# Optimization experiments

Hardware: AMD Instinct MI355X
Metric: run time of the kernel (lower is better)

The kernel has to match this reference:

```python
import jax, jax.numpy as jnp
from jax import lax

D_MODEL = 1024
BATCH = 32
SEQ = 2048
DEPTH = 4

CTX_LEN = 256
GRID_W = 64
N_EVEN = (DEPTH + 1) // 2
N_ODD = DEPTH // 2
RET_HEADS = 4
RET_DK = 128
RET_DV = 128
RET_CHUNK = 128
ATT_HEADS = 4
ATT_KV_HEADS = 2
ATT_HD = 128
Q_BLOCK = 128
ROPE_BASE = 10000.0
CM_WIDTH = 1024
CM_GROUPS = 8
CM_GROUP_DIM = CM_WIDTH // CM_GROUPS
CM_CHUNK = 128
FF_HIDDEN = 4 * D_MODEL
EPS = 1e-6
AB_SIZES = (RET_HEADS * RET_DK, RET_HEADS * RET_DK, RET_HEADS * RET_DV, RET_HEADS * RET_DV,
            ATT_HEADS * ATT_HD, ATT_KV_HEADS * ATT_HD, ATT_KV_HEADS * ATT_HD)
AB_IN_W = sum(AB_SIZES)
AB_OUT_W = RET_HEADS * RET_DV + ATT_HEADS * ATT_HD


def rms_norm(x, g):
    xf = x.astype(jnp.float32)
    y = xf * lax.rsqrt(jnp.mean(xf * xf, axis=-1, keepdims=True) + EPS)
    return (y * g.astype(jnp.float32)).astype(x.dtype)


def modulate(h, shift, scale):
    return h * (1.0 + scale) + shift


def grid_rope(L, hd):
    rows = L // GRID_W
    row = jnp.repeat(jnp.arange(rows, dtype=jnp.float32), GRID_W)
    col = jnp.tile(jnp.arange(GRID_W, dtype=jnp.float32), rows)
    n_freq = hd // 4
    inv = ROPE_BASE ** (-jnp.arange(n_freq, dtype=jnp.float32) / n_freq)
    ang = jnp.concatenate([row[:, None] * inv[None, :], col[:, None] * inv[None, :]], axis=-1)
    return jnp.cos(ang), jnp.sin(ang)


def apply_rope(x, cos, sin):
    half = x.shape[-1] // 2
    x1, x2 = x[..., :half], x[..., half:]
    cs, sn = cos[None, :, None, :], sin[None, :, None, :]
    out = jnp.concatenate([x1 * cs - x2 * sn, x1 * sn + x2 * cs], axis=-1)
    return out.astype(x.dtype)


def split_heads(t, n, d):
    return t.reshape(t.shape[0], t.shape[1], n, d)


def split_ab(p):
    out, start = [], 0
    for s in AB_SIZES:
        out.append(p[..., start:start + s])
        start += s
    return out


def retention_chunkwise(q, k, v, log_gamma, state0):
    B, L, H, dk = q.shape
    dv = v.shape[-1]
    C = RET_CHUNK
    N = L // C
    qc = q.reshape(B, N, C, H, dk)
    kc = k.reshape(B, N, C, H, dk)
    vc = v.reshape(B, N, C, H, dv)
    pos = jnp.arange(C, dtype=jnp.float32)
    rel = pos[:, None] - pos[None, :]
    decay = jnp.where((rel >= 0)[None], jnp.exp(jnp.maximum(rel, 0.0)[None] * log_gamma[:, None, None]), 0.0)
    scores = jnp.einsum('bnihd,bnjhd->bnhij', qc, kc) * decay
    intra = jnp.einsum('bnhij,bnjhe->bnihe', scores, vc)
    k_decay = jnp.exp((C - 1.0 - pos)[:, None] * log_gamma[None, :])
    q_decay = jnp.exp((pos + 1.0)[:, None] * log_gamma[None, :])
    chunk_decay = jnp.exp(C * log_gamma)[None, :, None, None]
    chunk_kv = jnp.einsum('bnjhd,jh,bnjhe->nbhde', kc, k_decay, vc)

    def step(state, kv_n):
        return chunk_decay * state + kv_n, state

    state_final, state_prev = lax.scan(step, state0, chunk_kv)
    cross = jnp.einsum('bnihd,nbhde->bnihe', qc, state_prev) * q_decay[None, None, :, :, None]
    return (intra + cross).reshape(B, L, H, dv), state_final


def retention_out(o, g):
    B, L, H, dv = o.shape
    of = o.astype(jnp.float32)
    mu = jnp.mean(of, axis=-1, keepdims=True)
    var = jnp.mean(jnp.square(of - mu), axis=-1, keepdims=True)
    y = ((of - mu) * lax.rsqrt(var + EPS)).reshape(B, L, H * dv)
    return y.astype(g.dtype) * jax.nn.silu(g)


def block_attention(q, k, v):
    B, Lq, H, hd = q.shape
    KV = k.shape[2]
    G = H // KV
    nb = Lq // Q_BLOCK
    scale = hd ** -0.5
    qb = q.reshape(B, nb, Q_BLOCK, KV, G, hd).transpose(1, 0, 2, 3, 4, 5)

    def one_block(qi):
        s = jnp.einsum('bqkgd,bskd->bkgqs', qi, k).astype(jnp.float32) * scale
        p = jax.nn.softmax(s, axis=-1)
        return jnp.einsum('bkgqs,bskd->bqkgd', p.astype(v.dtype), v)

    o = lax.map(one_block, qb)
    return o.transpose(1, 0, 2, 3, 4, 5).reshape(B, Lq, H * hd)


def mix_ab(h_lat, h_ctx, w_in, w_out, ret_decay, q_g, k_g):
    B, L, _ = h_lat.shape
    cos_r, sin_r = grid_rope(L, RET_DK)
    cos_a, sin_a = grid_rope(L, ATT_HD)
    lat = split_ab(h_lat @ w_in)
    ctx = split_ab(h_ctx @ w_in)
    flip = lambda t: jnp.flip(t, axis=1)
    rq_l = apply_rope(split_heads(lat[0], RET_HEADS, RET_DK), cos_r, sin_r)
    rk_l = apply_rope(split_heads(lat[1], RET_HEADS, RET_DK), cos_r, sin_r) * (RET_DK ** -0.5)
    rv_l = split_heads(lat[2], RET_HEADS, RET_DV)
    rq_c = split_heads(ctx[0], RET_HEADS, RET_DK)
    rk_c = split_heads(ctx[1], RET_HEADS, RET_DK) * (RET_DK ** -0.5)
    rv_c = split_heads(ctx[2], RET_HEADS, RET_DV)
    log_gamma = jax.nn.log_sigmoid(ret_decay.astype(jnp.float32))
    zero = jnp.zeros((B, RET_HEADS, RET_DK, RET_DV), jnp.float32)
    oc_f, st_f = retention_chunkwise(rq_c, rk_c, rv_c, log_gamma[0], zero)
    ol_f, _ = retention_chunkwise(rq_l, rk_l, rv_l, log_gamma[0], st_f)
    oc_b, st_b = retention_chunkwise(flip(rq_c), flip(rk_c), flip(rv_c), log_gamma[1], zero)
    ol_b, _ = retention_chunkwise(flip(rq_l), flip(rk_l), flip(rv_l), log_gamma[1], st_b)
    ret_l = retention_out(ol_f + flip(ol_b), lat[3])
    ret_c = retention_out(oc_f + flip(oc_b), ctx[3])
    aq_l = apply_rope(rms_norm(split_heads(lat[4], ATT_HEADS, ATT_HD), q_g), cos_a, sin_a)
    ak_l = apply_rope(rms_norm(split_heads(lat[5], ATT_KV_HEADS, ATT_HD), k_g), cos_a, sin_a)
    av_l = split_heads(lat[6], ATT_KV_HEADS, ATT_HD)
    aq_c = rms_norm(split_heads(ctx[4], ATT_HEADS, ATT_HD), q_g)
    ak_c = rms_norm(split_heads(ctx[5], ATT_KV_HEADS, ATT_HD), k_g)
    av_c = split_heads(ctx[6], ATT_KV_HEADS, ATT_HD)
    att_l = block_attention(aq_l, jnp.concatenate([ak_c, ak_l], axis=1), jnp.concatenate([av_c, av_l], axis=1))
    att_c = block_attention(aq_c, ak_c, av_c)
    out_l = jnp.concatenate([ret_l, att_l], axis=-1) @ w_out
    out_c = jnp.concatenate([ret_c, att_c], axis=-1) @ w_out
    return out_l, out_c


def mix_chunk_mlp(h, w_in, v_g, w_s, b_s, w_out):
    B, L, _ = h.shape
    z = jax.nn.gelu(h @ w_in)
    u, v = z[..., :CM_WIDTH], z[..., CM_WIDTH:]
    v = rms_norm(v, v_g)
    vc = v.reshape(B, L // CM_CHUNK, CM_CHUNK, CM_GROUPS, CM_GROUP_DIM)
    sv = jnp.einsum('gpq,bnqgd->bnpgd', w_s, vc) + b_s.T[None, None, :, :, None]
    return (u * sv.reshape(B, L, CM_WIDTH)) @ w_out


def sq_relu_mlp(h, w1, w2):
    return jnp.square(jax.nn.relu(h @ w1)) @ w2


def setup_inputs(seed: int = 0) -> dict:
    key = jax.random.key(seed)
    ks = jax.random.split(key, 24)
    f32 = jnp.float32

    def nrm(k, shape, scale):
        return jax.random.normal(k, shape, f32) * scale

    def gain(k, shape):
        return 1.0 + 0.01 * jax.random.normal(k, shape, f32)

    base = 1.0 - 2.0 ** (-5.0 - jnp.arange(RET_HEADS, dtype=f32))
    logit = jnp.log(base) - jnp.log1p(-base)
    ret_decay = logit[None, None, :] + 0.05 * jax.random.normal(ks[10], (N_EVEN, 2, RET_HEADS), f32)
    return {
        'x': nrm(ks[0], (BATCH, SEQ, D_MODEL), 1.0),
        'c': nrm(ks[1], (BATCH, D_MODEL), 1.0),
        'ctx': nrm(ks[2], (BATCH, CTX_LEN, D_MODEL), 1.0),
        'c_ctx': nrm(ks[3], (D_MODEL,), 1.0),
        'mod_w': nrm(ks[4], (DEPTH, D_MODEL, 6 * D_MODEL), D_MODEL ** -0.5),
        'mod_b': nrm(ks[5], (DEPTH, 6 * D_MODEL), 0.01),
        'norm1_g': gain(ks[6], (DEPTH, D_MODEL)),
        'norm2_g': gain(ks[7], (DEPTH, D_MODEL)),
        'ab_w_in': nrm(ks[8], (N_EVEN, D_MODEL, AB_IN_W), D_MODEL ** -0.5),
        'ab_w_out': nrm(ks[9], (N_EVEN, AB_OUT_W, D_MODEL), AB_OUT_W ** -0.5),
        'ret_decay': ret_decay,
        'att_q_norm_g': gain(ks[11], (N_EVEN, ATT_HD)),
        'att_k_norm_g': gain(ks[12], (N_EVEN, ATT_HD)),
        'cm_w_in': nrm(ks[13], (N_ODD, D_MODEL, 2 * CM_WIDTH), D_MODEL ** -0.5),
        'cm_v_norm_g': gain(ks[14], (N_ODD, CM_WIDTH)),
        'cm_w_s': nrm(ks[15], (N_ODD, CM_GROUPS, CM_CHUNK, CM_CHUNK), CM_CHUNK ** -0.5),
        'cm_b_s': gain(ks[16], (N_ODD, CM_GROUPS, CM_CHUNK)),
        'cm_w_out': nrm(ks[17], (N_ODD, CM_WIDTH, D_MODEL), CM_WIDTH ** -0.5),
        'ff_w1': nrm(ks[18], (DEPTH, D_MODEL, FF_HIDDEN), D_MODEL ** -0.5),
        'ff_w2': nrm(ks[19], (DEPTH, FF_HIDDEN, D_MODEL), FF_HIDDEN ** -0.5),
    }


def reference(x, c, ctx, c_ctx, mod_w, mod_b, norm1_g, norm2_g, ab_w_in, ab_w_out, ret_decay,
              att_q_norm_g, att_k_norm_g, cm_w_in, cm_v_norm_g, cm_w_s, cm_b_s, cm_w_out, ff_w1, ff_w2):
    silu_c = jax.nn.silu(c)
    silu_cc = jax.nn.silu(c_ctx)
    h_stream = ctx
    for l in range(DEPTH):
        last = l == DEPTH - 1
        is_even = l % 2 == 0
        i = l // 2
        mod_lat = (silu_c @ mod_w[l] + mod_b[l])[:, None, :]
        mod_ctx = silu_cc @ mod_w[l] + mod_b[l]
        sh1, sc1, g1, sh2, sc2, g2 = jnp.split(mod_lat, 6, axis=-1)
        csh1, csc1, cg1, csh2, csc2, cg2 = jnp.split(mod_ctx, 6, axis=-1)
        h_lat = modulate(rms_norm(x, norm1_g[l]), sh1, sc1)
        if is_even or not last:
            h_ctx = modulate(rms_norm(h_stream, norm1_g[l]), csh1, csc1)
        if is_even:
            o_lat, o_ctx = mix_ab(h_lat, h_ctx, ab_w_in[i], ab_w_out[i], ret_decay[i],
                                  att_q_norm_g[i], att_k_norm_g[i])
        else:
            o_lat = mix_chunk_mlp(h_lat, cm_w_in[i], cm_v_norm_g[i], cm_w_s[i], cm_b_s[i], cm_w_out[i])
            if not last:
                o_ctx = mix_chunk_mlp(h_ctx, cm_w_in[i], cm_v_norm_g[i], cm_w_s[i], cm_b_s[i], cm_w_out[i])
        x = x + g1 * o_lat
        x = x + g2 * sq_relu_mlp(modulate(rms_norm(x, norm2_g[l]), sh2, sc2), ff_w1[l], ff_w2[l])
        if not last:
            h_stream = h_stream + cg1 * o_ctx
            h_stream = h_stream + cg2 * sq_relu_mlp(modulate(rms_norm(h_stream, norm2_g[l]), csh2, csc2),
                                                     ff_w1[l], ff_w2[l])
    return x
```

## Files before the change

### kernel.hip

```cpp
#include <hip/hip_runtime.h>
#include <hip/hip_cooperative_groups.h>
#include <cstdio>
#include <cstdint>
namespace cg = cooperative_groups;

namespace pg8 {
#define PG8_LAS __attribute__((address_space(3)))
typedef unsigned short bf16_t;
typedef short bf16x8 __attribute__((ext_vector_type(8)));
typedef float f32x4 __attribute__((ext_vector_type(4)));
typedef unsigned u32x4 __attribute__((ext_vector_type(4)));
constexpr int BM = 256, BK = 64, HALF = 128, HTB = HALF * BK * 2, STAGE_BYTES = 8 * HTB, NXCD = 8, WGM = 8;

__host__ __device__ __forceinline__ int lds_byte(int r, int c) { const int st = (r >> 4) * 2 + (c >> 5), rr = r & 15, cc = c & 31, ob = rr * 64 + cc * 2; return st * 1024 + (ob ^ (((ob >> 9) & 1) << 5)); }
__host__ __device__ __forceinline__ void stage_rc(int b, int& R, int& C) { const int st = b / 1024, sb = b % 1024, swz = sb ^ (((sb >> 9) & 1) << 5); R = (st >> 1) * 16 + swz / 64; C = (st & 1) * 32 + (swz % 64) / 2; }
__host__ __device__ __forceinline__ int perm32(int rho) { const int n = rho >> 4, i = rho & 15; return 8 * (i >> 2) + 4 * n + (i & 3); }

struct Unit { int pm, pn; };
struct Gemm { const bf16_t* A; const bf16_t* Bt; int M, N, K; };

struct StaticOrder {
    int nM, nN, nwg, G, c;
    __host__ __device__ void init(int M, int N, int G_, int c_) { nM = M / BM; nN = N / BM; nwg = nM * nN; G = G_; c = c_; }
    __host__ __device__ bool next(int i, Unit& u) const {
        const long L = (long)i * G + c; if (L >= nwg) return false;
        int wgid = (int)L; { const int q = nwg / NXCD, r = nwg % NXCD, xcd = wgid % NXCD, off = wgid / NXCD; wgid = (xcd < r ? xcd * (q + 1) : r * (q + 1) + (xcd - r) * q) + off; }
        const int nig = WGM * nN, gid = wgid / nig, fm = gid * WGM, gsz = (nM - fm) < WGM ? (nM - fm) : WGM;
        u.pm = fm + ((wgid % nig) % gsz); u.pn = (wgid % nig) / gsz; return true;
    }
    __device__ __forceinline__ void a_ready(const Unit&) const {}
    __device__ __forceinline__ void done(const Unit&) const {}
};

__device__ __forceinline__ unsigned cvt_pk_bf16(float lo, float hi) { unsigned r; asm volatile("v_cvt_pk_bf16_f32 %0, %1, %2" : "=v"(r) : "v"(lo), "v"(hi)); return r; }
__device__ __forceinline__ float gelu_tanh(float x) {
    const float u = 0.7978845608f * (x + 0.044715f * x * x * x);
    const float e = __builtin_amdgcn_exp2f(-2.885390082f * u);
    return x * __builtin_amdgcn_rcpf(1.0f + e);
}
constexpr int RLAT_ROWS = 65536;
template <int ACT> struct EpiBf16 {
    static constexpr bool PERM = true, AFTER_DRAIN = false;
    bf16_t* O; int ldc; float* ssq;
    __device__ __forceinline__ void operator()(const f32x4 (&acc)[2][2][4][2], const Unit& u, int wr, int wc, int fr, int fq) const {
        const int row0 = u.pm * BM + wr * 64 + fr; const int col0 = u.pn * BM + wc * 32 + 8 * fq;
        const bool dossq = (ACT == 1) && (u.pn >= 4);
#pragma unroll
        for (int ai = 0; ai < 2; ++ai)
#pragma unroll
            for (int m = 0; m < 4; ++m) { bf16_t* rowp = O + (size_t)(row0 + ai * HALF + m * 16) * ldc + col0; float ss = 0.f;
#pragma unroll
                for (int bj = 0; bj < 2; ++bj) { f32x4 v0 = acc[ai][bj][m][0], v1 = acc[ai][bj][m][1];
                    if (ACT == 1) {
#pragma unroll
                        for (int e = 0; e < 4; ++e) { v0[e] = gelu_tanh(v0[e]); v1[e] = gelu_tanh(v1[e]); }
                        ss += (v0[0] * v0[0] + v0[1] * v0[1]) + (v0[2] * v0[2] + v0[3] * v0[3]) + (v1[0] * v1[0] + v1[1] * v1[1]) + (v1[2] * v1[2] + v1[3] * v1[3]);
                    }
                    if (ACT == 2) {
#pragma unroll
                        for (int e = 0; e < 4; ++e) { const float a = fmaxf(v0[e], 0.f), b = fmaxf(v1[e], 0.f); v0[e] = a * a; v1[e] = b * b; }
                    }
                    u32x4 w; w.x = cvt_pk_bf16(v0[0], v0[1]); w.y = cvt_pk_bf16(v0[2], v0[3]); w.z = cvt_pk_bf16(v1[0], v1[1]); w.w = cvt_pk_bf16(v1[2], v1[3]);
                    *(u32x4*)(rowp + bj * HALF) = w; }
                if (ACT == 1) { if (dossq) { ss += __shfl_xor(ss, 16); ss += __shfl_xor(ss, 32);
                    if (fq == 0) ssq[(size_t)(row0 + ai * HALF + m * 16) * 16 + (u.pn - 4) * 4 + wc] = ss; } }
            }
    }
};
struct EpiGate {
    static constexpr bool PERM = false, AFTER_DRAIN = false;
    const float* xin_lat; const float* xin_ctx; float* xout_lat; float* xout_ctx; const float* modg;
    __device__ __forceinline__ void operator()(const f32x4 (&acc)[2][2][4][2], const Unit& u, int wr, int wc, int fr, int fq) const {
        const bool lat = u.pm < 256; const int bidx = lat ? (u.pm >> 3) : 32;
        const float* xi = lat ? xin_lat + (size_t)u.pm * BM * 1024 : xin_ctx + (size_t)(u.pm - 256) * BM * 1024;
        float* xo = lat ? xout_lat + (size_t)u.pm * BM * 1024 : xout_ctx + (size_t)(u.pm - 256) * BM * 1024;
        const int col0 = u.pn * BM + wc * 32 + 4 * fq;
        const float* gp = modg + (size_t)bidx * 6144 + col0;
        f32x4 gv[2][2];
#pragma unroll
        for (int bj = 0; bj < 2; ++bj)
#pragma unroll
            for (int n = 0; n < 2; ++n) gv[bj][n] = *(const f32x4*)(gp + bj * HALF + n * 16);
#pragma unroll
        for (int ai = 0; ai < 2; ++ai)
#pragma unroll
            for (int m = 0; m < 4; ++m) { const size_t off = (size_t)(wr * 64 + fr + ai * HALF + m * 16) * 1024 + col0;
#pragma unroll
                for (int bj = 0; bj < 2; ++bj)
#pragma unroll
                    for (int n = 0; n < 2; ++n) { const f32x4 xv = *(const f32x4*)(xi + off + bj * HALF + n * 16);
                        *(f32x4*)(xo + off + bj * HALF + n * 16) = xv + gv[bj][n] * acc[ai][bj][m][n]; }
                if (m & 1) asm volatile("" ::: "memory"); }
    }
};

template <class Epi, class Sched, bool ALIGN_EPI = false, bool SP2 = false>
__device__ __forceinline__ void gemm_phase(PG8_LAS unsigned char* lds, const Gemm g, const Sched& S, const Epi& E) {
    int tid_ = threadIdx.x; asm volatile("" : "+v"(tid_));
    const int tid = tid_, wid = __builtin_amdgcn_readfirstlane(tid >> 6), lane = tid & 63, wr = wid >> 2, wc = wid & 3, fr = lane & 15, fq = lane >> 4;
    const int K = g.K, nt = K / BK;
    unsigned voffA[2], voffB[2];
#pragma unroll
    for (int i = 0; i < 2; ++i) { int R, C; stage_rc(tid * 16 + i * 8192, R, C); const int Rb = Epi::PERM ? ((R & ~31) + perm32(R & 31)) : R;
        voffA[i] = (unsigned)(R * K + C) * 2u; voffB[i] = (unsigned)(Rb * K + C) * 2u; }
    const size_t kstep = (size_t)(BK * 2);
    const size_t hstep = (size_t)HALF * K * 2;
    const size_t tstep = 2 * hstep;
    const unsigned ldsw = (unsigned)wid * 1024u;
    const int aoff = lds_byte(wr * 64 + fr, fq * 8), boff = lds_byte(wc * 32 + fr, fq * 8);
#define PG8_SA(b, h) (((b) * 2 + (h)) * HTB)
#define PG8_SB(b, h) ((4 + (b) * 2 + (h)) * HTB)
#define PG8_STAGE(bufoff, gbase, voff) do { _Pragma("unroll") for (int _i = 0; _i < 2; ++_i) \
        __builtin_amdgcn_global_load_lds((const unsigned*)((const char*)(gbase) + (voff)[_i]), (PG8_LAS unsigned*)(lds + (bufoff) + ldsw + _i * 8192), 16, 0, 0); } while (0)
#define PG8_LDA(dst, b, h) do { _Pragma("unroll") for (int m = 0; m < 4; ++m) _Pragma("unroll") for (int k = 0; k < 2; ++k) dst[m][k] = *(const PG8_LAS bf16x8*)(lds + PG8_SA(b, h) + aoff + m * 2048 + k * 1024); } while (0)
#define PG8_LDB(dst, b, h) do { _Pragma("unroll") for (int n = 0; n < 2; ++n) _Pragma("unroll") for (int k = 0; k < 2; ++k) dst[n][k] = *(const PG8_LAS bf16x8*)(lds + PG8_SB(b, h) + boff + n * 2048 + k * 1024); } while (0)
#define PG8_MMA(ai, bj, At, Bt) do { __builtin_amdgcn_s_setprio(1); _Pragma("unroll") for (int m = 0; m < 4; ++m) _Pragma("unroll") for (int n = 0; n < 2; ++n) _Pragma("unroll") for (int k = 0; k < 2; ++k) \
        acc[ai][bj][m][n] = __builtin_amdgcn_mfma_f32_16x16x32_bf16(Bt[n][k], At[m][k], acc[ai][bj][m][n], 0, 0, 0); __builtin_amdgcn_s_setprio(0); } while (0)
#define PG8_WAIT_V(n) asm volatile("s_waitcnt vmcnt(" #n ")" ::: "memory")
#define PG8_WAIT_L(n) asm volatile("s_waitcnt lgkmcnt(" #n ")" ::: "memory")
#define PG8_BAR __builtin_amdgcn_s_barrier()
#define PG8_SCHED __builtin_amdgcn_sched_barrier(0)
    Unit cur, nxt; int ui = 0;
    if (!S.next(0, cur)) return;
    f32x4 acc[2][2][4][2];
#pragma unroll
    for (int a = 0; a < 2; ++a)
#pragma unroll
        for (int b = 0; b < 2; ++b)
// ... 314 lines not shown
    float* MOD = (float*)(ws + WS_MOD);
#pragma unroll 1
    for (int pass = 0; pass < 2; ++pass) {
        const int j0 = pass * 17;
        for (int e = tid; e < 17 * 1024; e += 512) { const int jj = e >> 10, k = e & 1023, j = j0 + jj; float v = 0.f;
            if (j < 33) { const float cv = (j < 32) ? a.c[j * 1024 + k] : a.c_ctx[k]; v = cv / (1.0f + __expf(-cv)); }
            T[k * 20 + jj] = v; }
        __syncthreads();
        for (int item = blockIdx.x; item < 4 * 96; item += G) {
            const int l = item / 96, n0 = (item % 96) * 64;
            float acc[17];
#pragma unroll
            for (int jj = 0; jj < 17; ++jj) acc[jj] = 0.f;
            const float* wp = a.mod_w + ((size_t)l * 1024 + wave * 128) * 6144 + n0 + lane;
#pragma unroll 4
            for (int kk = 0; kk < 128; ++kk) { const float wv = wp[(size_t)kk * 6144]; const float* tp = T + (wave * 128 + kk) * 20;
                const f32x4 t0 = *(const f32x4*)(tp), t1 = *(const f32x4*)(tp + 4), t2 = *(const f32x4*)(tp + 8), t3 = *(const f32x4*)(tp + 12); const float t16 = tp[16];
                acc[0] += t0[0] * wv; acc[1] += t0[1] * wv; acc[2] += t0[2] * wv; acc[3] += t0[3] * wv;
                acc[4] += t1[0] * wv; acc[5] += t1[1] * wv; acc[6] += t1[2] * wv; acc[7] += t1[3] * wv;
                acc[8] += t2[0] * wv; acc[9] += t2[1] * wv; acc[10] += t2[2] * wv; acc[11] += t2[3] * wv;
                acc[12] += t3[0] * wv; acc[13] += t3[1] * wv; acc[14] += t3[2] * wv; acc[15] += t3[3] * wv; acc[16] += t16 * wv; }
#pragma unroll
            for (int jj = 0; jj < 17; ++jj) red[(jj * 8 + wave) * 64 + lane] = acc[jj];
            __syncthreads();
            for (int e = tid; e < 17 * 64; e += 512) { const int jj = e >> 6, ln = e & 63, j = j0 + jj; float s = 0.f;
#pragma unroll
                for (int w = 0; w < 8; ++w) s += red[(jj * 8 + w) * 64 + ln];
                if (j < 33) MOD[((size_t)l * 33 + j) * 6144 + n0 + ln] = s + a.mod_b[l * 6144 + n0 + ln]; }
            __syncthreads();
        }
        __syncthreads();
    }
}

__device__ __forceinline__ void norm_phase(const float* xlat, const float* xctx, const float* g, const float* modl, int which, bf16_t* XN, int Mrows, int ngw) {
    int tid_ = threadIdx.x; asm volatile("" : "+v"(tid_)); const int lane = tid_ & 63, gw = blockIdx.x * 8 + (tid_ >> 6);
    for (int r = gw; r < Mrows; r += ngw) {
        const float* src = r < RLAT ? xlat + (size_t)r * 1024 : xctx + (size_t)(r - RLAT) * 1024;
        const int bidx = r < RLAT ? (r >> 11) : 32;
        const float* mp = modl + (size_t)bidx * 6144 + which * 3072;
        f32x4 v[4]; float s = 0.f;
#pragma unroll
        for (int j = 0; j < 4; ++j) { v[j] = ((const f32x4*)src)[lane + 64 * j]; s += (v[j][0] * v[j][0] + v[j][1] * v[j][1]) + (v[j][2] * v[j][2] + v[j][3] * v[j][3]); }
        const float rinv = rsqrtf(wave_sum(s) * (1.0f / 1024.0f) + EPS);
        u32x2* o8 = (u32x2*)(XN + (size_t)r * 1024);
#pragma unroll
        for (int j = 0; j < 4; ++j) { const int c4 = lane + 64 * j; const f32x4 gv = ((const f32x4*)g)[c4], sh = ((const f32x4*)mp)[c4], sc = ((const f32x4*)(mp + 1024))[c4];
            const f32x4 y = (v[j] * rinv * gv) * (sc + 1.0f) + sh; u32x2 w; w.x = cvtpk(y[0], y[1]); w.y = cvtpk(y[2], y[3]); o8[c4] = w; }
    }
}

__device__ __forceinline__ void ropenorm_phase(bf16_t* P, const float* ropec, const float* ropes, const float* qg, const float* kg, int ngw) {
    int tid_ = threadIdx.x; asm volatile("" : "+v"(tid_)); const int lane = tid_ & 63, gw = blockIdx.x * 8 + (tid_ >> 6);
    const float qg1 = qg[lane], qg2 = qg[64 + lane], kg1 = kg[lane], kg2 = kg[64 + lane];
    for (int r = gw; r < RTOT; r += ngw) {
        bf16_t* prow = P + (size_t)r * NIN; const bool lat = r < RLAT; float cs = 1.f, sn = 0.f;
        if (lat) { const int t = r & 2047; cs = ropec[t * 64 + lane]; sn = ropes[t * 64 + lane]; }
        if (lat) {
#pragma unroll
            for (int h = 0; h < 4; ++h) { bf16_t* p = prow + h * 128 + lane; const float x1 = bf2f(p[0]), x2 = bf2f(p[64]); p[0] = (bf16_t)f2bf(x1 * cs - x2 * sn); p[64] = (bf16_t)f2bf(x1 * sn + x2 * cs); }
        }
#pragma unroll
        for (int h = 0; h < 4; ++h) { bf16_t* p = prow + 512 + h * 128 + lane; const float x1 = bf2f(p[0]) * 0.088388347648318440f, x2 = bf2f(p[64]) * 0.088388347648318440f;
            p[0] = (bf16_t)f2bf(x1 * cs - x2 * sn); p[64] = (bf16_t)f2bf(x1 * sn + x2 * cs); }
#pragma unroll
        for (int h = 0; h < 4; ++h) { bf16_t* p = prow + 2048 + h * 128 + lane; float x1 = bf2f(p[0]), x2 = bf2f(p[64]);
            const float rinv = rsqrtf(wave_sum(x1 * x1 + x2 * x2) * (1.0f / 128.0f) + EPS); x1 *= rinv * qg1; x2 *= rinv * qg2;
            p[0] = (bf16_t)f2bf(x1 * cs - x2 * sn); p[64] = (bf16_t)f2bf(x1 * sn + x2 * cs); }
#pragma unroll
        for (int h = 0; h < 2; ++h) { bf16_t* p = prow + 2560 + h * 128 + lane; float x1 = bf2f(p[0]), x2 = bf2f(p[64]);
            const float rinv = rsqrtf(wave_sum(x1 * x1 + x2 * x2) * (1.0f / 128.0f) + EPS); x1 *= rinv * kg1; x2 *= rinv * kg2;
            p[0] = (bf16_t)f2bf(x1 * cs - x2 * sn); p[64] = (bf16_t)f2bf(x1 * sn + x2 * cs); }
    }
}

__device__ __forceinline__ int chunk_rowbase(int b, int cid) { return cid < 2 ? RLAT + b * 256 + cid * 128 : b * 2048 + (cid - 2) * 128; }

__device__ __forceinline__ void ret_state_unit(const bf16_t* P, bf16_t* ST, int b, int h, int dir, float lg2, char* lds) {
    int tid_ = threadIdx.x; asm volatile("" : "+v"(tid_)); const int tid = tid_, wid = tid >> 6, lane = tid & 63, r32 = lane & 31, hi = lane >> 5;
    const int db = wid & 3, eh = wid >> 2;
    const int sr = tid >> 4, sc = (tid & 15) * 8;
    char* Kt = lds; char* Vt = lds + 32768;
    const int vbA = (int)(uintptr_t)Kt + v_rd_base(lane) + db * 512;
    const int vbB = (int)(uintptr_t)Vt + v_rd_base(lane) + eh * 1024;
    const float cd = exp2f(128.0f * lg2);
    f32x16 st[2] = {};
    bf16_t* STu = ST + (size_t)((b * 4 + h) * 2 + dir) * 18 * 16384;
#pragma unroll 1
    for (int s = 0; s < 18; ++s) {
        const int cid = dir == 0 ? s : (s == 0 ? 1 : (s == 1 ? 0 : 19 - s));
        bf16_t* Sp = STu + (size_t)cid * 16384;
#pragma unroll
        for (int t = 0; t < 2; ++t)
#pragma unroll
            for (int rg = 0; rg < 4; ++rg) { const int e = (2 * eh + t) * 32 + r32, d = db * 32 + 8 * rg + 4 * hi;
                u32x2 w; w.x = cvtpk(st[t][4 * rg + 0], st[t][4 * rg + 1]); w.y = cvtpk(st[t][4 * rg + 2], st[t][4 * rg + 3]); *(u32x2*)(Sp + e * 128 + d) = w; }
        if (s == 17) break;
        const int rowbase = chunk_rowbase(b, cid);
        __syncthreads();
#pragma unroll
        for (int q = 0; q < 4; ++q) { const int key = q * 32 + sr; const bf16_t* pr = P + (size_t)(rowbase + key) * NIN + h * 128 + sc;
            const bf16x8 kv = *reinterpret_cast<const bf16x8*>(pr + 512); const bf16x8 vv = *reinterpret_cast<const bf16x8*>(pr + 1024);
            const float kd = exp2f(lg2 * (float)(dir ? key : 127 - key));
            u32x4 w;
            w.x = cvtpk(bf2f((bf16_t)vv[0]) * kd, bf2f((bf16_t)vv[1]) * kd); w.y = cvtpk(bf2f((bf16_t)vv[2]) * kd, bf2f((bf16_t)vv[3]) * kd);
            w.z = cvtpk(bf2f((bf16_t)vv[4]) * kd, bf2f((bf16_t)vv[5]) * kd); w.w = cvtpk(bf2f((bf16_t)vv[6]) * kd, bf2f((bf16_t)vv[7]) * kd);
            const int off = (key >> 6) * 16384 + v_st(key & 63, sc);
            *(bf16x8*)(Kt + off) = kv; *(u32x4*)(Vt + off) = w; }
        __syncthreads();
        f32x16 acc[2] = {};
#pragma unroll
        for (int tile = 0; tile < 2; ++tile) {
#define RS_STEP(KS) do { const s16x4 al = tr_read<v_rd_off(0, KS, 0)>(vbA + tile * 16384), ah = tr_read<v_rd_off(0, KS, 1)>(vbA + tile * 16384); \
            const s16x4 b0l = tr_read<v_rd_off(0, KS, 0)>(vbB + tile * 16384), b0h = tr_read<v_rd_off(0, KS, 1)>(vbB + tile * 16384); \
            const s16x4 b1l = tr_read<v_rd_off(1, KS, 0)>(vbB + tile * 16384), b1h = tr_read<v_rd_off(1, KS, 1)>(vbB + tile * 16384); \
            asm volatile("s_waitcnt lgkmcnt(0)" ::: "memory"); SBAR(); \
            acc[0] = __builtin_amdgcn_mfma_f32_32x32x16_bf16(PKLH(al, ah), PKLH(b0l, b0h), acc[0], 0, 0, 0); \
            acc[1] = __builtin_amdgcn_mfma_f32_32x32x16_bf16(PKLH(al, ah), PKLH(b1l, b1h), acc[1], 0, 0, 0); } while (0)
            RS_STEP(0); RS_STEP(1); RS_STEP(2); RS_STEP(3);
#undef RS_STEP
        }
#pragma unroll
        for (int t = 0; t < 2; ++t)
#pragma unroll
            for (int r = 0; r < 16; ++r) st[t][r] = st[t][r] * cd + acc[t][r];
// ... 88 lines not shown
        w.z = cvtpk(bf2f((bf16_t)vv[4]) * rinv * g1[0], bf2f((bf16_t)vv[5]) * rinv * g1[1]); w.w = cvtpk(bf2f((bf16_t)vv[6]) * rinv * g1[2], bf2f((bf16_t)vv[7]) * rinv * g1[3]);
        *(u32x4*)(Vt + (key >> 6) * 16384 + v_st(key & 63, sc)) = w; }
    __syncthreads();
    f32x16 acc[2] = {};
    const int vb = (int)(uintptr_t)Vt + v_rd_base(lane) + dh * 1024;
#pragma unroll
    for (int tile = 0; tile < 2; ++tile) {
#define GT_STEP(KS) do { const s16x4 b0l = tr_read<v_rd_off(0, KS, 0)>(vb + tile * 16384), b0h = tr_read<v_rd_off(0, KS, 1)>(vb + tile * 16384); \
        const s16x4 b1l = tr_read<v_rd_off(1, KS, 0)>(vb + tile * 16384), b1h = tr_read<v_rd_off(1, KS, 1)>(vb + tile * 16384); \
        asm volatile("s_waitcnt lgkmcnt(0)" ::: "memory"); SBAR(); \
        acc[0] = __builtin_amdgcn_mfma_f32_32x32x16_bf16(af[tile * 4 + KS], PKLH(b0l, b0h), acc[0], 0, 0, 0); \
        acc[1] = __builtin_amdgcn_mfma_f32_32x32x16_bf16(af[tile * 4 + KS], PKLH(b1l, b1h), acc[1], 0, 0, 0); } while (0)
        GT_STEP(0); GT_STEP(1); GT_STEP(2); GT_STEP(3);
#undef GT_STEP
    }
#pragma unroll
    for (int r = 0; r < 16; ++r) { const int p = pb * 32 + crow(r, hi); const float bias = bs[g * 128 + p];
        const bf16_t* up = Z + (size_t)(rowbase + p) * 2048 + g * 128; bf16_t* gp = Gout + (size_t)(rowbase + p) * DM + g * 128;
#pragma unroll
        for (int t = 0; t < 2; ++t) { const int d = (2 * dh + t) * 32 + r32; gp[d] = (bf16_t)f2bf(bf2f(up[d]) * (acc[t][r] + bias)); } }
}


#ifdef NO_ATT
#define PH_ATT(...) do {} while (0)
#else
#define PH_ATT(...) __VA_ARGS__
#endif
#ifdef NO_RS
#define PH_RS(...) do {} while (0)
#else
#define PH_RS(...) __VA_ARGS__
#endif
#ifdef NO_RO
#define PH_RO(...) do {} while (0)
#else
#define PH_RO(...) __VA_ARGS__
#endif
#ifdef NO_GT
#define PH_GT(...) do {} while (0)
#else
#define PH_GT(...) __VA_ARGS__
#endif
#ifdef NO_PRO
#define PH_PRO(...) do {} while (0)
#else
#define PH_PRO(...) __VA_ARGS__
#endif
#ifdef NO_GEMM
#define PH_GEMM(...) do {} while (0)
#else
#define PH_GEMM(...) __VA_ARGS__
#endif
__global__ void __launch_bounds__(512, 2) mk_fwd(Args a) {
    extern __shared__ __attribute__((aligned(16))) unsigned char lds_raw[];
    cg::grid_group grid = cg::this_grid();
    char* lds = (char*)lds_raw;
    int tid_ = threadIdx.x; asm volatile("" : "+v"(tid_)); const int tid = tid_, lane = tid & 63, wave = __builtin_amdgcn_readfirstlane(tid >> 6);
    const int G = gridDim.x, bx = blockIdx.x;
    const int gw = bx * 8 + wave, NGW = G * 8;
    unsigned char* ws = a.ws;
    float* MOD = (float*)(ws + WS_MOD);
    const float* ropec = (const float*)(ws + WS_ROPE); const float* ropes = ropec + 2048 * 64;
    bf16_t* XN = (bf16_t*)(ws + WS_XN); bf16_t* BIG = (bf16_t*)(ws + WS_BIG); bf16_t* ST = (bf16_t*)(ws + WS_ST);
    float* XCTX = (float*)(ws + WS_XCTX); float* SSQ = (float*)(ws + WS_SSQ);
    PG8_LAS unsigned char* glds = (PG8_LAS unsigned char*)lds_raw;

    PH_PRO(prologue(a, lds, G));
    grid.sync();

#pragma unroll 1
    for (int l = 0; l < DEPTH; ++l) {
        const bool even = (l & 1) == 0; const int li = l >> 1;
        const int Mrows = (l == DEPTH - 1) ? RLAT : RTOT;
        const float* modl = MOD + (size_t)l * 33 * 6144;
        const float* xin_lat = (l == 0) ? a.x : a.out; const float* xin_ctx = (l == 0) ? a.ctx : XCTX;
        norm_phase(xin_lat, xin_ctx, a.norm1_g + l * 1024, modl, 0, XN, Mrows, NGW);
        grid.sync();
        if (even) {
            { pg8::Gemm g{XN, (const bf16_t*)(ws + WS_WABIN) + (size_t)li * 3072 * 1024, Mrows, NIN, DM}; pg8::StaticOrder S; S.init(Mrows, NIN, G, bx);
              pg8::EpiBf16<0> E{BIG, NIN, nullptr};
              PH_GEMM(pg8::gemm_phase<pg8::EpiBf16<0>, pg8::StaticOrder, true, true>(glds, g, S, E)); }
            grid.sync();
            ropenorm_phase(BIG, ropec, ropes, a.q_g + li * 128, a.k_g + li * 128, NGW);
            grid.sync();
            const float rd_f[1] = {0};
            (void)rd_f;
            for (int u = bx; u < 1024 + 256 + 128; u += G) {
                if (u < 1024) {
                    const int rnd = u >> 8, v = u & 255, x = v & 7, y = v >> 3; const int grp = rnd * 16 + x * 2 + (y >> 4);
                    const int b = grp >> 1, kvh = grp & 1, h = kvh * 2 + ((y >> 3) & 1), qb = y & 7;
                    const bf16_t* Pl = BIG + (size_t)(b * 2048) * NIN; const bf16_t* Pc = BIG + (size_t)(RLAT + b * 256) * NIN;
                    PH_ATT(attn::body(Pl + (size_t)(qb * 256) * NIN + 2048 + h * 128, Pc + 2560 + kvh * 128, Pc + 2816 + kvh * 128, 256,
                               Pl + 2560 + kvh * 128, Pl + 2816 + kvh * 128, XN + (size_t)(b * 2048 + qb * 256) * DM + 512 + h * 128, 2304, lds));
                    __syncthreads();
                } else if (u < 1280) {
                    const int v = u - 1024, b = v >> 3, h = (v >> 1) & 3, dir = v & 1;
                    const float xd = a.ret_decay[(li * 2 + dir) * 4 + h]; const float lg2 = -log1pf(expf(-xd)) * 1.4426950408889634f;
                    PH_RS(ret_state_unit(BIG, ST, b, h, dir, lg2, lds));
                } else {
                    const int v = u - 1280, b = v >> 2, h = v & 3, kvh = h >> 1;
                    const bf16_t* Pc = BIG + (size_t)(RLAT + b * 256) * NIN;
                    PH_ATT(attn::body(Pc + 2048 + h * 128, Pc + 2560 + kvh * 128, Pc + 2816 + kvh * 128, 256, Pc, Pc, XN + (size_t)(RLAT + b * 256) * DM + 512 + h * 128, 256, lds));
                    __syncthreads();
                }
            }
            grid.sync();
            for (int u = bx; u < 32 * 4 * 18; u += G) {
                const int cid = u % 18, bh = u / 18, b = bh >> 2, h = bh & 3;
                const float xf_ = a.ret_decay[(li * 2 + 0) * 4 + h], xb_ = a.ret_decay[(li * 2 + 1) * 4 + h];
                const float lgf = -log1pf(expf(-xf_)) * 1.4426950408889634f, lgb = -log1pf(expf(-xb_)) * 1.4426950408889634f;
                PH_RO(ret_out_unit(BIG, ST, XN, b, h, cid, lgf, lgb, lds));
            }
            __syncthreads();
            grid.sync();
            { pg8::Gemm g{XN, (const bf16_t*)(ws + WS_WABOUT) + (size_t)li * 1024 * 1024, Mrows, DM, DM}; pg8::StaticOrder S; S.init(Mrows, DM, G, bx);
              pg8::EpiGate E{xin_lat, xin_ctx, a.out, XCTX, modl + 2048};
              PH_GEMM(pg8::gemm_phase<pg8::EpiGate, pg8::StaticOrder, true, true>(glds, g, S, E)); }
            grid.sync();
        } else {
            { pg8::Gemm g{XN, (const bf16_t*)(ws + WS_WCMIN) + (size_t)li * 2048 * 1024, Mrows, 2048, DM}; pg8::StaticOrder S; S.init(Mrows, 2048, G, bx);
              pg8::EpiBf16<1> E{BIG, 2048, SSQ};
              PH_GEMM(pg8::gemm_phase<pg8::EpiBf16<1>, pg8::StaticOrder, true, true>(glds, g, S, E)); }
            grid.sync();
            for (int u = bx; u < (Mrows / 128) * 8; u += G)
                PH_GT(gate_unit(BIG, SSQ, a.cm_v_g + li * 1024, (const bf16_t*)(ws + WS_WSB) + (size_t)li * 8 * 128 * 128, a.cm_b_s + li * 8 * 128, XN, u >> 3, u & 7, lds));
            __syncthreads();
            grid.sync();
            { pg8::Gemm g{XN, (const bf16_t*)(ws + WS_WCMOUT) + (size_t)li * 1024 * 1024, Mrows, DM, DM}; pg8::StaticOrder S; S.init(Mrows, DM, G, bx);
              pg8::EpiGate E{xin_lat, xin_ctx, a.out, XCTX, modl + 2048};
              PH_GEMM(pg8::gemm_phase<pg8::EpiGate, pg8::StaticOrder, true, true>(glds, g, S, E)); }
            grid.sync();
        }
        norm_phase(a.out, XCTX, a.norm2_g + l * 1024, modl, 1, XN, Mrows, NGW);
        grid.sync();
        { pg8::Gemm g{XN, (const bf16_t*)(ws + WS_WFF1) + (size_t)l * 4096 * 1024, Mrows, FF, DM}; pg8::StaticOrder S; S.init(Mrows, FF, G, bx);
          pg8::EpiBf16<2> E{BIG, FF, nullptr};
          PH_GEMM(pg8::gemm_phase<pg8::EpiBf16<2>, pg8::StaticOrder, true, true>(glds, g, S, E)); }
        grid.sync();
        { pg8::Gemm g{BIG, (const bf16_t*)(ws + WS_WFF2) + (size_t)l * 1024 * 4096, Mrows, DM, FF}; pg8::StaticOrder S; S.init(Mrows, DM, G, bx);
          pg8::EpiGate E{a.out, XCTX, a.out, XCTX, modl + 5 * 1024};
          PH_GEMM(pg8::gemm_phase<pg8::EpiGate, pg8::StaticOrder, true, true>(glds, g, S, E)); }
        grid.sync();
    }
}

extern "C" void kernel_launch(void* const* d_in, const int* in_sizes, int n_in, void* d_out, int out_size, void* d_ws, size_t ws_size, hipStream_t stream) {
    static int grid = 0;
    if (grid == 0) {
        if (n_in != 20 || out_size != RLAT * DM || ws_size < WS_END) { fprintf(stderr, "kernel_launch: unexpected shapes: n_in %d out %d ws %zu (need %zu)\n", n_in, out_size, ws_size, (size_t)WS_END); grid = -1; return; }
        int dev = 0, cus = 0, per_cu = 0;
        (void)hipGetDevice(&dev);
        (void)hipDeviceGetAttribute(&cus, hipDeviceAttributeMultiprocessorCount, dev);
        if (hipFuncSetAttribute((const void*)mk_fwd, hipFuncAttributeMaxDynamicSharedMemorySize, LDS_BYTES) != hipSuccess) { fprintf(stderr, "kernel_launch: hipFuncSetAttribute failed\n"); grid = -1; return; }
        (void)hipOccupancyMaxActiveBlocksPerMultiprocessor(&per_cu, (const void*)mk_fwd, 512, LDS_BYTES);
        if (per_cu < 1) { fprintf(stderr, "kernel_launch: occupancy query says %d blocks per CU\n", per_cu); per_cu = 1; }
        grid = cus * per_cu;
    }
    if (grid < 0) return;
    Args a{};
    a.x = (const float*)d_in[0]; a.c = (const float*)d_in[1]; a.ctx = (const float*)d_in[2]; a.c_ctx = (const float*)d_in[3]; a.mod_w = (const float*)d_in[4]; a.mod_b = (const float*)d_in[5];
    a.norm1_g = (const float*)d_in[6]; a.norm2_g = (const float*)d_in[7]; a.ab_w_in = (const float*)d_in[8]; a.ab_w_out = (const float*)d_in[9]; a.ret_decay = (const float*)d_in[10];
    a.q_g = (const float*)d_in[11]; a.k_g = (const float*)d_in[12]; a.cm_w_in = (const float*)d_in[13]; a.cm_v_g = (const float*)d_in[14]; a.cm_w_s = (const float*)d_in[15]; a.cm_b_s = (const float*)d_in[16];
    a.cm_w_out = (const float*)d_in[17]; a.ff_w1 = (const float*)d_in[18]; a.ff_w2 = (const float*)d_in[19];
    a.out = (float*)d_out; a.ws = (unsigned char*)d_ws; a.ph_lo = 0; a.ph_hi = 0;
    void* args[] = {&a};
    hipError_t e = hipLaunchCooperativeKernel((const void*)mk_fwd, dim3(grid), dim3(512), args, LDS_BYTES, stream);
    if (e != hipSuccess) fprintf(stderr, "kernel_launch: cooperative launch failed: %s (grid %d)\n", hipGetErrorString(e), grid);
}
```

Baseline: 10.87 ms.

## Replace grid.sync with hierarchical per-XCD barrier and vectorize rope/QK-norm phase

Most grid-wide cooperative syncs are replaced by a custom two-level atomic barrier: blocks first count in per-XCD, then one leader per XCD joins a top-level counter. The aim is to cut the cost of the many grid barriers between phases. The rope and QK-norm phase is also rewritten so each lane handles 8 contiguous bf16 values with vector loads, stores and shuffles instead of scalar per-lane work. The change also adds debug macros (DUPMASK/DUPSYNC/DUPGATE) for duplicating phases, a dummy-output flag in the epilogue, and a workspace memset before each launch. The barrier relies on relaxed atomics, fences and a spin timeout, which brings correctness and ordering risk.

```diff
diff --git a/kernel.hip b/kernel.hip
--- a/kernel.hip
+++ b/kernel.hip
@@ -69,11 +69,11 @@
 };
 struct EpiGate {
     static constexpr bool PERM = false, AFTER_DRAIN = false;
-    const float* xin_lat; const float* xin_ctx; float* xout_lat; float* xout_ctx; const float* modg;
+    bool dummy; const float* xin_lat; const float* xin_ctx; float* xout_lat; float* xout_ctx; const float* modg;
     __device__ __forceinline__ void operator()(const f32x4 (&acc)[2][2][4][2], const Unit& u, int wr, int wc, int fr, int fq) const {
         const bool lat = u.pm < 256; const int bidx = lat ? (u.pm >> 3) : 32;
         const float* xi = lat ? xin_lat + (size_t)u.pm * BM * 1024 : xin_ctx + (size_t)(u.pm - 256) * BM * 1024;
-        float* xo = lat ? xout_lat + (size_t)u.pm * BM * 1024 : xout_ctx + (size_t)(u.pm - 256) * BM * 1024;
+        float* xo = dummy ? xout_ctx + (size_t)(756u << 18) + (size_t)(u.pm & 31) * BM * 1024 : (lat ? xout_lat + (size_t)u.pm * BM * 1024 : xout_ctx + (size_t)(u.pm - 256) * BM * 1024);
         const int col0 = u.pn * BM + wc * 32 + 4 * fq;
         const float* gp = modg + (size_t)bidx * 6144 + col0;
         f32x4 gv[2][2];
@@ -494,25 +494,43 @@
 
 __device__ __forceinline__ void ropenorm_phase(bf16_t* P, const float* ropec, const float* ropes, const float* qg, const float* kg, int ngw) {
     int tid_ = threadIdx.x; asm volatile("" : "+v"(tid_)); const int lane = tid_ & 63, gw = blockIdx.x * 8 + (tid_ >> 6);
-    const float qg1 = qg[lane], qg2 = qg[64 + lane], kg1 = kg[lane], kg2 = kg[64 + lane];
+    const int sub = lane & 7, hs = lane >> 3;
+    float ga1[8], ga2[8];
+    { const float* gsel = hs < 4 ? qg : kg;
+#pragma unroll
+      for (int e = 0; e < 8; ++e) { ga1[e] = gsel[sub * 8 + e]; ga2[e] = gsel[64 + sub * 8 + e]; } }
+    const int col0 = (hs < 4 ? hs * 128 : 512 + (hs - 4) * 128) + sub * 8;
+    const int col1 = (hs < 4 ? 2048 + hs * 128 : 2560 + ((hs - 4) & 1) * 128) + sub * 8;
+    const float mul0 = hs < 4 ? 1.0f : 0.088388347648318440f;
     for (int r = gw; r < RTOT; r += ngw) {
-        bf16_t* prow = P + (size_t)r * NIN; const bool lat = r < RLAT; float cs = 1.f, sn = 0.f;
-        if (lat) { const int t = r & 2047; cs = ropec[t * 64 + lane]; sn = ropes[t * 64 + lane]; }
-        if (lat) {
-#pragma unroll
-            for (int h = 0; h < 4; ++h) { bf16_t* p = prow + h * 128 + lane; const float x1 = bf2f(p[0]), x2 = bf2f(p[64]); p[0] = (bf16_t)f2bf(x1 * cs - x2 * sn); p[64] = (bf16_t)f2bf(x1 * sn + x2 * cs); }
-        }
-#pragma unroll
-        for (int h = 0; h < 4; ++h) { bf16_t* p = prow + 512 + h * 128 + lane; const float x1 = bf2f(p[0]) * 0.088388347648318440f, x2 = bf2f(p[64]) * 0.088388347648318440f;
-            p[0] = (bf16_t)f2bf(x1 * cs - x2 * sn); p[64] = (bf16_t)f2bf(x1 * sn + x2 * cs); }
-#pragma unroll
-        for (int h = 0; h < 4; ++h) { bf16_t* p = prow + 2048 + h * 128 + lane; float x1 = bf2f(p[0]), x2 = bf2f(p[64]);
-            const float rinv = rsqrtf(wave_sum(x1 * x1 + x2 * x2) * (1.0f / 128.0f) + EPS); x1 *= rinv * qg1; x2 *= rinv * qg2;
-            p[0] = (bf16_t)f2bf(x1 * cs - x2 * sn); p[64] = (bf16_t)f2bf(x1 * sn + x2 * cs); }
-#pragma unroll
-        for (int h = 0; h < 2; ++h) { bf16_t* p = prow + 2560 + h * 128 + lane; float x1 = bf2f(p[0]), x2 = bf2f(p[64]);
-            const float rinv = rsqrtf(wave_sum(x1 * x1 + x2 * x2) * (1.0f / 128.0f) + EPS); x1 *= rinv * kg1; x2 *= rinv * kg2;
-            p[0] = (bf16_t)f2bf(x1 * cs - x2 * sn); p[64] = (bf16_t)f2bf(x1 * sn + x2 * cs); }
+        bf16_t* prow = P + (size_t)r * NIN; const bool lat = r < RLAT;
+        float cs[8], sn[8];
+        if (lat) { const int t = r & 2047; const f32x4 c0 = *(const f32x4*)(ropec + t * 64 + sub * 8), c1 = *(const f32x4*)(ropec + t * 64 + sub * 8 + 4);
+                   const f32x4 s0 = *(const f32x4*)(ropes + t * 64 + sub * 8), s1 = *(const f32x4*)(ropes + t * 64 + sub * 8 + 4);
+#pragma unroll
+                   for (int e = 0; e < 4; ++e) { cs[e] = c0[e]; cs[4 + e] = c1[e]; sn[e] = s0[e]; sn[4 + e] = s1[e]; } }
+        else {
+#pragma unroll
+            for (int e = 0; e < 8; ++e) { cs[e] = 1.f; sn[e] = 0.f; } }
+        const bf16x8 a1 = *reinterpret_cast<const bf16x8*>(prow + col0), a2 = *reinterpret_cast<const bf16x8*>(prow + col0 + 64);
+        const bf16x8 b1 = *reinterpret_cast<const bf16x8*>(prow + col1), b2 = *reinterpret_cast<const bf16x8*>(prow + col1 + 64);
+        if (lat || hs >= 4) { float o1[8], o2[8];
+#pragma unroll
+            for (int e = 0; e < 8; ++e) { const float x1 = bf2f((bf16_t)a1[e]) * mul0, x2 = bf2f((bf16_t)a2[e]) * mul0; o1[e] = x1 * cs[e] - x2 * sn[e]; o2[e] = x1 * sn[e] + x2 * cs[e]; }
+            u32x4 w1, w2; w1.x = cvtpk(o1[0], o1[1]); w1.y = cvtpk(o1[2], o1[3]); w1.z = cvtpk(o1[4], o1[5]); w1.w = cvtpk(o1[6], o1[7]);
+            w2.x = cvtpk(o2[0], o2[1]); w2.y = cvtpk(o2[2], o2[3]); w2.z = cvtpk(o2[4], o2[5]); w2.w = cvtpk(o2[6], o2[7]);
+            *(u32x4*)(prow + col0) = w1; *(u32x4*)(prow + col0 + 64) = w2; }
+        { float y1[8], y2[8]; float ss = 0.f;
+#pragma unroll
+          for (int e = 0; e < 8; ++e) { y1[e] = bf2f((bf16_t)b1[e]); y2[e] = bf2f((bf16_t)b2[e]); ss += y1[e] * y1[e] + y2[e] * y2[e]; }
+          ss += __shfl_xor(ss, 1); ss += __shfl_xor(ss, 2); ss += __shfl_xor(ss, 4);
+          const float rinv = rsqrtf(ss * (1.0f / 128.0f) + EPS);
+          if (hs < 6) { float o1[8], o2[8];
+#pragma unroll
+            for (int e = 0; e < 8; ++e) { const float x1 = y1[e] * rinv * ga1[e], x2 = y2[e] * rinv * ga2[e]; o1[e] = x1 * cs[e] - x2 * sn[e]; o2[e] = x1 * sn[e] + x2 * cs[e]; }
+            u32x4 w1, w2; w1.x = cvtpk(o1[0], o1[1]); w1.y = cvtpk(o1[2], o1[3]); w1.z = cvtpk(o1[4], o1[5]); w1.w = cvtpk(o1[6], o1[7]);
+            w2.x = cvtpk(o2[0], o2[1]); w2.y = cvtpk(o2[2], o2[3]); w2.z = cvtpk(o2[4], o2[5]); w2.w = cvtpk(o2[6], o2[7]);
+            *(u32x4*)(prow + col1) = w1; *(u32x4*)(prow + col1 + 64) = w2; } }
     }
 }
 
@@ -707,6 +725,86 @@
 #else
 #define PH_GEMM(...) __VA_ARGS__
 #endif
+
+#ifndef DUPMASK
+#define DUPMASK 0
+#endif
+#ifndef DUPSYNC
+#define DUPSYNC 0
+#endif
+#ifndef DUPGATE
+#define DUPGATE 0
+#endif
+#define GSYNC() do { xcd_barrier(bar); if (DUPSYNC) xcd_barrier(bar); } while (0)
+#define REPS(id) ((((DUPMASK) >> (id)) & 1) ? 2 : 1)
+#define XB_TMO      128
+#define XB_XCNT(j)  (256  + 64 * (j))
+#define XB_XSUB(j)  (1280 + 64 * (j))
+#define XB_XGEN(j)  (2304 + 64 * (j))
+#define XB_TOP      3328
+#define XB_TOPGEN   3392
+#define XCD_BAR_WORDS 3456
+#define XB_SPIN_CAP (1u << 18)
+
+__device__ __forceinline__ unsigned xb_ld(unsigned* p)              { return __hip_atomic_load(p, __ATOMIC_RELAXED, __HIP_MEMORY_SCOPE_AGENT); }
+__device__ __forceinline__ unsigned xb_add(unsigned* p, unsigned v) { return __hip_atomic_fetch_add(p, v, __ATOMIC_RELAXED, __HIP_MEMORY_SCOPE_AGENT); }
+__device__ __forceinline__ unsigned xb_xcc_id() { return (unsigned)__builtin_amdgcn_s_getreg((3 << 11) | 20) & 0xFu; }
+#define XB_SPIN(cond, bar) do { unsigned _sp = 0; while (cond) { __builtin_amdgcn_s_sleep(1); \
+    if ((++_sp & 255u) == 0u) { if (xb_ld(&(bar)[XB_TMO])) break; if (_sp > XB_SPIN_CAP) { atomicAdd(&(bar)[XB_TMO], 1u); break; } } } } while (0)
+
+struct XcdBarrier {
+    unsigned* bar; unsigned x;
+    volatile __attribute__((address_space(3))) unsigned* st;
+};
+
+__device__ __forceinline__ XcdBarrier xcd_barrier_post(unsigned* bar, volatile __attribute__((address_space(3))) unsigned* st) {
+    XcdBarrier b; b.bar = bar; b.x = xb_xcc_id(); b.st = st;
+    if (threadIdx.x == 0) (void)xb_add(&bar[XB_XCNT(b.x)], 1u);
+    return b;
+}
+__device__ __forceinline__ void xcd_barrier_complete(unsigned* bar, unsigned x, unsigned& nloc, unsigned& nx) {
+    const unsigned G = gridDim.x * gridDim.y * gridDim.z;
+    unsigned sum, cnt, mine, sp = 0u;
+    for (;;) {
+        sum = 0u; cnt = 0u; mine = 0u;
+#pragma unroll
+        for (unsigned j = 0; j < 16; ++j) { const unsigned c = xb_ld(&bar[XB_XCNT(j)]); sum += c; cnt += (c > 0u) ? 1u : 0u; mine = (j == x) ? c : mine; }
+        if (sum == G) break;
+        __builtin_amdgcn_s_sleep(1);
+        if ((++sp & 255u) == 0u) { if (xb_ld(&bar[XB_TMO])) break; if (sp > XB_SPIN_CAP) { atomicAdd(&bar[XB_TMO], 1u); break; } }
+    }
+    nloc = mine > 0u ? mine : 1u; nx = cnt > 0u ? cnt : 1u;
+}
+
+__device__ __forceinline__ void xcd_barrier(const XcdBarrier& b) {
+    asm volatile("s_waitcnt vmcnt(0)" ::: "memory");
+    __syncthreads();
+    if (threadIdx.x == 0) {
+        unsigned* bar = b.bar;
+        __builtin_amdgcn_s_waitcnt(0);
+        unsigned nloc = b.st[0], nx = b.st[1];
+        if (nloc == 0u) { xcd_barrier_complete(bar, b.x, nloc, nx); b.st[0] = nloc; b.st[1] = nx; }
+        const unsigned old = xb_add(&bar[XB_XSUB(b.x)], 1u);
+        const unsigned gen = old / nloc;
+        if (old + 1u == (gen + 1u) * nloc) {
+            __builtin_amdgcn_fence(__ATOMIC_RELEASE, "agent");
+            asm volatile("s_waitcnt vmcnt(0)" ::: "memory");
+            const unsigned og = xb_add(&bar[XB_TOP], 1u);
+            const unsigned tg = og / nx;
+            if (og + 1u == (tg + 1u) * nx) xb_add(&bar[XB_TOPGEN], 1u);
+            else XB_SPIN(xb_ld(&bar[XB_TOPGEN]) == tg, bar);
+            __builtin_amdgcn_fence(__ATOMIC_ACQUIRE, "agent");
+            xb_add(&bar[XB_XGEN(b.x)], 1u);
+            asm volatile("s_waitcnt vmcnt(0)" ::: "memory");
+        } else {
+            XB_SPIN(xb_ld(&bar[XB_XGEN(b.x)]) == gen, bar);
+            __builtin_amdgcn_fence(__ATOMIC_ACQUIRE, "agent");
+            asm volatile("s_waitcnt vmcnt(0)" ::: "memory");
+        }
+    }
+    __syncthreads();
+}
+
 __global__ void __launch_bounds__(512, 2) mk_fwd(Args a) {
     extern __shared__ __attribute__((aligned(16))) unsigned char lds_raw[];
     cg::grid_group grid = cg::this_grid();
@@ -720,9 +818,15 @@
     bf16_t* XN = (bf16_t*)(ws + WS_XN); bf16_t* BIG = (bf16_t*)(ws + WS_BIG); bf16_t* ST = (bf16_t*)(ws + WS_ST);
     float* XCTX = (float*)(ws + WS_XCTX); float* SSQ = (float*)(ws + WS_SSQ);
     PG8_LAS unsigned char* glds = (PG8_LAS unsigned char*)lds_raw;
-
+    volatile __attribute__((address_space(3))) unsigned* bst = (volatile __attribute__((address_space(3))) unsigned*)(glds + 147392);
+    if (threadIdx.x < 2) bst[threadIdx.x] = 0u;
+    __syncthreads();
+    XcdBarrier bar = xcd_barrier_post((unsigned*)ws + 4096, bst);
+
+for (int rep = 0; rep < REPS(0); ++rep) {
     PH_PRO(prologue(a, lds, G));
     grid.sync();
+}
 
 #pragma unroll 1
     for (int l = 0; l < DEPTH; ++l) {
@@ -730,17 +834,22 @@
         const int Mrows = (l == DEPTH - 1) ? RLAT : RTOT;
         const float* modl = MOD + (size_t)l * 33 * 6144;
         const float* xin_lat = (l == 0) ? a.x : a.out; const float* xin_ctx = (l == 0) ? a.ctx : XCTX;
+for (int rep = 0; rep < REPS(1); ++rep) {
         norm_phase(xin_lat, xin_ctx, a.norm1_g + l * 1024, modl, 0, XN, Mrows, NGW);
-        grid.sync();
+        GSYNC();
+}
         if (even) {
+for (int rep = 0; rep < REPS(2); ++rep) {
             { pg8::Gemm g{XN, (const bf16_t*)(ws + WS_WABIN) + (size_t)li * 3072 * 1024, Mrows, NIN, DM}; pg8::StaticOrder S; S.init(Mrows, NIN, G, bx);
               pg8::EpiBf16<0> E{BIG, NIN, nullptr};
               PH_GEMM(pg8::gemm_phase<pg8::EpiBf16<0>, pg8::StaticOrder, true, true>(glds, g, S, E)); }
-            grid.sync();
+            GSYNC();
+}
             ropenorm_phase(BIG, ropec, ropes, a.q_g + li * 128, a.k_g + li * 128, NGW);
-            grid.sync();
+            GSYNC();
             const float rd_f[1] = {0};
             (void)rd_f;
+for (int rep = 0; rep < REPS(4); ++rep) {
             for (int u = bx; u < 1024 + 256 + 128; u += G) {
                 if (u < 1024) {
                     const int rnd = u >> 8, v = u & 255, x = v & 7, y = v >> 3; const int grp = rnd * 16 + x * 2 + (y >> 4);
@@ -760,7 +869,9 @@
                     __syncthreads();
                 }
             }
-            grid.sync();
+            GSYNC();
+}
+for (int rep = 0; rep < REPS(5); ++rep) {
             for (int u = bx; u < 32 * 4 * 18; u += G) {
                 const int cid = u % 18, bh = u / 18, b = bh >> 2, h = bh & 3;
                 const float xf_ = a.ret_decay[(li * 2 + 0) * 4 + h], xb_ = a.ret_decay[(li * 2 + 1) * 4 + h];
@@ -768,35 +879,47 @@
                 PH_RO(ret_out_unit(BIG, ST, XN, b, h, cid, lgf, lgb, lds));
             }
             __syncthreads();
-            grid.sync();
-            { pg8::Gemm g{XN, (const bf16_t*)(ws + WS_WABOUT) + (size_t)li * 1024 * 1024, Mrows, DM, DM}; pg8::StaticOrder S; S.init(Mrows, DM, G, bx);
-              pg8::EpiGate E{xin_lat, xin_ctx, a.out, XCTX, modl + 2048};
+            GSYNC();
+}
+            for (int rep = 0; rep < (DUPGATE ? 2 : 1); ++rep) { const bool dummy_ = DUPGATE && rep == 0;
+{ pg8::Gemm g{XN, (const bf16_t*)(ws + WS_WABOUT) + (size_t)li * 1024 * 1024, Mrows, DM, DM}; pg8::StaticOrder S; S.init(Mrows, DM, G, bx);
+              pg8::EpiGate E{dummy_, xin_lat, xin_ctx, a.out, XCTX, modl + 2048};
               PH_GEMM(pg8::gemm_phase<pg8::EpiGate, pg8::StaticOrder, true, true>(glds, g, S, E)); }
-            grid.sync();
+            GSYNC(); }
         } else {
+for (int rep = 0; rep < REPS(7); ++rep) {
             { pg8::Gemm g{XN, (const bf16_t*)(ws + WS_WCMIN) + (size_t)li * 2048 * 1024, Mrows, 2048, DM}; pg8::StaticOrder S; S.init(Mrows, 2048, G, bx);
               pg8::EpiBf16<1> E{BIG, 2048, SSQ};
               PH_GEMM(pg8::gemm_phase<pg8::EpiBf16<1>, pg8::StaticOrder, true, true>(glds, g, S, E)); }
-            grid.sync();
+            GSYNC();
+}
+for (int rep = 0; rep < REPS(8); ++rep) {
             for (int u = bx; u < (Mrows / 128) * 8; u += G)
                 PH_GT(gate_unit(BIG, SSQ, a.cm_v_g + li * 1024, (const bf16_t*)(ws + WS_WSB) + (size_t)li * 8 * 128 * 128, a.cm_b_s + li * 8 * 128, XN, u >> 3, u & 7, lds));
             __syncthreads();
-            grid.sync();
-            { pg8::Gemm g{XN, (const bf16_t*)(ws + WS_WCMOUT) + (size_t)li * 1024 * 1024, Mrows, DM, DM}; pg8::StaticOrder S; S.init(Mrows, DM, G, bx);
-              pg8::EpiGate E{xin_lat, xin_ctx, a.out, XCTX, modl + 2048};
+            GSYNC();
+}
+            for (int rep = 0; rep < (DUPGATE ? 2 : 1); ++rep) { const bool dummy_ = DUPGATE && rep == 0;
+{ pg8::Gemm g{XN, (const bf16_t*)(ws + WS_WCMOUT) + (size_t)li * 1024 * 1024, Mrows, DM, DM}; pg8::StaticOrder S; S.init(Mrows, DM, G, bx);
+              pg8::EpiGate E{dummy_, xin_lat, xin_ctx, a.out, XCTX, modl + 2048};
               PH_GEMM(pg8::gemm_phase<pg8::EpiGate, pg8::StaticOrder, true, true>(glds, g, S, E)); }
-            grid.sync();
+            GSYNC(); }
         }
+for (int rep = 0; rep < REPS(10); ++rep) {
         norm_phase(a.out, XCTX, a.norm2_g + l * 1024, modl, 1, XN, Mrows, NGW);
-        grid.sync();
+        GSYNC();
+}
+for (int rep = 0; rep < REPS(11); ++rep) {
         { pg8::Gemm g{XN, (const bf16_t*)(ws + WS_WFF1) + (size_t)l * 4096 * 1024, Mrows, FF, DM}; pg8::StaticOrder S; S.init(Mrows, FF, G, bx);
           pg8::EpiBf16<2> E{BIG, FF, nullptr};
           PH_GEMM(pg8::gemm_phase<pg8::EpiBf16<2>, pg8::StaticOrder, true, true>(glds, g, S, E)); }
-        grid.sync();
-        { pg8::Gemm g{BIG, (const bf16_t*)(ws + WS_WFF2) + (size_t)l * 1024 * 4096, Mrows, DM, FF}; pg8::StaticOrder S; S.init(Mrows, DM, G, bx);
-          pg8::EpiGate E{a.out, XCTX, a.out, XCTX, modl + 5 * 1024};
+        GSYNC();
+}
+        for (int rep = 0; rep < (DUPGATE ? 2 : 1); ++rep) { const bool dummy_ = DUPGATE && rep == 0;
+{ pg8::Gemm g{BIG, (const bf16_t*)(ws + WS_WFF2) + (size_t)l * 1024 * 4096, Mrows, DM, FF}; pg8::StaticOrder S; S.init(Mrows, DM, G, bx);
+          pg8::EpiGate E{dummy_, a.out, XCTX, a.out, XCTX, modl + 5 * 1024};
           PH_GEMM(pg8::gemm_phase<pg8::EpiGate, pg8::StaticOrder, true, true>(glds, g, S, E)); }
-        grid.sync();
+        GSYNC(); }
     }
 }
 
@@ -813,6 +936,7 @@
         grid = cus * per_cu;
     }
     if (grid < 0) return;
+    if (hipMemsetAsync(d_ws, 0, 65536, stream) != hipSuccess) { fprintf(stderr, "kernel_launch: memset failed\n"); return; }
     Args a{};
     a.x = (const float*)d_in[0]; a.c = (const float*)d_in[1]; a.ctx = (const float*)d_in[2]; a.c_ctx = (const float*)d_in[3]; a.mod_w = (const float*)d_in[4]; a.mod_b = (const float*)d_in[5];
     a.norm1_g = (const float*)d_in[6]; a.norm2_g = (const float*)d_in[7]; a.ab_w_in = (const float*)d_in[8]; a.ab_w_out = (const float*)d_in[9]; a.ret_decay = (const float*)d_in[10];
```

Measured after the change: 10.26 ms. 5.6% less time.
